# Kernel optimization log

Hardware: AMD Instinct MI355X
Metric: run time of the kernel (lower is better)

The kernel has to match this reference:

```python
import math
import jax
import jax.numpy as jnp
from jax import lax

D_MODEL = 2048
BATCH = 2
SEQ = 8192
DEPTH = 4

N_MIXERS = 3
HEAD_DIM = 128
ROPE_THETA = 10000.0
NORM_EPS = 1e-6
D_FF = 4 * D_MODEL
BAND_BLOCK = 128

NSA_HEADS = D_MODEL // HEAD_DIM
NSA_KV_GROUPS = 4
NSA_REP = NSA_HEADS // NSA_KV_GROUPS
NSA_KV_WIDTH = NSA_KV_GROUPS * HEAD_DIM
CMP_BLOCK = 32
CMP_STRIDE = 16
CMP_HIDDEN = 4 * HEAD_DIM
SEL_BLOCK = 64
SEL_TOPK = 16
NSA_WINDOW = 512
NSA_Q_CHUNK = 64
FORCED_BONUS = 1e9
NSA_IN_WIDTH = NSA_HEADS * HEAD_DIM + 6 * NSA_KV_WIDTH + 3 * NSA_HEADS

DIL_HEADS = D_MODEL // HEAD_DIM
DIL_PATTERNS = ((128, 1), (512, 4), (2048, 16))
DIL_IN_WIDTH = len(DIL_PATTERNS) * 3 * DIL_HEADS * HEAD_DIM

D_RNN = 2688
RNN_BLOCKS = 16
RNN_BLOCK_DIM = D_RNN // RNN_BLOCKS
CONV_WIDTH = 4
LRU_C = 8.0


F32 = jnp.float32


def rmsnorm(x, gain):
    x32 = x.astype(F32)
    return x32 * lax.rsqrt(jnp.mean(x32 * x32, axis=-1, keepdims=True) + NORM_EPS) * gain.astype(F32)


def modulate(x, gain, shift, scale):
    return (rmsnorm(x, gain) * (1.0 + scale.astype(F32)) + shift.astype(F32)).astype(x.dtype)


def rope_tables(seq):
    inv_freq = ROPE_THETA ** (-jnp.arange(0, HEAD_DIM, 2, dtype=F32) / HEAD_DIM)
    ang = jnp.arange(seq, dtype=F32)[:, None] * inv_freq[None, :]
    return jnp.cos(ang), jnp.sin(ang)


def rope(t, cos, sin):
    t1, t2 = jnp.split(t, 2, axis=-1)
    return jnp.concatenate([t1 * cos - t2 * sin, t1 * sin + t2 * cos], axis=-1)


def banded_attention(q, k, v, window, block):
    q, k, v = q.astype(F32), k.astype(F32), v.astype(F32)
    N, G, R, L, dh = q.shape
    blk = min(block, L)
    nb = -(-L // blk)
    lp = nb * blk
    nw = -(-window // blk)
    q = jnp.pad(q, ((0, 0), (0, 0), (0, 0), (0, lp - L), (0, 0)))
    kv_pad = ((0, 0), (0, 0), (nw * blk, lp - L), (0, 0))
    kb = jnp.pad(k, kv_pad).reshape(N, G, nb + nw, blk, dh)
    vb = jnp.pad(v, kv_pad).reshape(N, G, nb + nw, blk, dh)
    kw = jnp.concatenate([kb[:, :, s:s + nb] for s in range(nw + 1)], axis=3)
    vw = jnp.concatenate([vb[:, :, s:s + nb] for s in range(nw + 1)], axis=3)
    qb = q.reshape(N, G, R, nb, blk, dh)
    s = jnp.einsum('ngrbqd,ngbkd->ngrbqk', qb, kw) / math.sqrt(dh)
    qpos = jnp.arange(nb)[:, None] * blk + jnp.arange(blk)[None, :]
    kpos = jnp.arange(nb)[:, None] * blk - nw * blk + jnp.arange((nw + 1) * blk)[None, :]
    diff = qpos[:, :, None] - kpos[:, None, :]
    mask = (diff >= 0) & (diff <= window) & (kpos[:, None, :] >= 0)
    s = jnp.where(mask, s, -jnp.inf)
    m = jnp.max(s, axis=-1, keepdims=True)
    p = jnp.exp(s - m)
    l = jnp.sum(p, axis=-1, keepdims=True)
    out = jnp.einsum('ngrbqk,ngbkd->ngrbqd', p, vw) / l
    lse = (m + jnp.log(l))[..., 0]
    out = out.reshape(N, G, R, lp, dh)[:, :, :, :L]
    lse = lse.reshape(N, G, R, lp)[:, :, :, :L]
    return out, lse


def nsa_mixer(h, w_in, cmp_pe, cmp_w1, cmp_w2, w_out, cos, sin):
    B, S, _ = h.shape
    G, R, dh = NSA_KV_GROUPS, NSA_REP, HEAD_DIM
    scale = 1.0 / math.sqrt(dh)
    hq = NSA_HEADS * dh
    proj = (h @ w_in).astype(F32)
    q = proj[..., :hq].reshape(B, S, G, R, dh).transpose(0, 2, 3, 1, 4)
    kv = proj[..., hq:hq + 6 * NSA_KV_WIDTH].reshape(B, S, 6, G, dh).transpose(2, 0, 3, 1, 4)
    k_cmp, v_cmp, k_sel, v_sel, k_win, v_win = kv[0], kv[1], kv[2], kv[3], kv[4], kv[5]
    gates = jax.nn.sigmoid(proj[..., hq + 6 * NSA_KV_WIDTH:]).reshape(B, S, G, R, 3)
    gates = gates.transpose(4, 0, 2, 3, 1)[..., None]
    q_rot = rope(q, cos, sin)
    k_sel = rope(k_sel, cos, sin)
    k_win = rope(k_win, cos, sin)

    ratio = CMP_BLOCK // CMP_STRIDE
    n_cmp = S // CMP_STRIDE - ratio + 1

    def compress(t, pe, w1, w2):
        pieces = t.reshape(B, G, S // CMP_STRIDE, CMP_STRIDE, dh)
        blocks = jnp.concatenate([pieces[:, :, j:j + n_cmp] for j in range(ratio)], axis=3) + pe.astype(F32)
        flat = blocks.reshape(B, G, n_cmp, CMP_BLOCK * dh)
        return jax.nn.gelu(flat @ w1.astype(F32)) @ w2.astype(F32)

    k_c = compress(k_cmp, cmp_pe[0], cmp_w1[0], cmp_w2[0])
    v_c = compress(v_cmp, cmp_pe[1], cmp_w1[1], cmp_w2[1])
    cmp_start = jnp.arange(n_cmp) * CMP_STRIDE
    cmp_end = cmp_start + CMP_BLOCK - 1

    n_sb = S // SEL_BLOCK
    n_top = min(SEL_TOPK, n_sb)
    sel_ids = jnp.arange(n_sb)
    sel_start = sel_ids * SEL_BLOCK
    overlap = ((cmp_start[:, None] < sel_start[None, :] + SEL_BLOCK)
               & (cmp_start[:, None] + CMP_BLOCK > sel_start[None, :])).astype(F32)
    k_sb = k_sel.reshape(B, G, n_sb, SEL_BLOCK, dh)
    v_sb = v_sel.reshape(B, G, n_sb, SEL_BLOCK, dh)
    gather_blocks = jax.vmap(jax.vmap(lambda blocks, ix: blocks[ix]))

    def chunk(ci):
        start = ci * NSA_Q_CHUNK
        qc = lax.dynamic_slice_in_dim(q, start, NSA_Q_CHUNK, axis=3)
        qrc = lax.dynamic_slice_in_dim(q_rot, start, NSA_Q_CHUNK, axis=3)
        t = start + jnp.arange(NSA_Q_CHUNK)
        s = jnp.einsum('bgrqd,bgnd->bgrqn', qc, k_c) * scale
        s = jnp.where(cmp_end[None, :] <= t[:, None], s, -jnp.inf)
        m = jnp.max(s, axis=-1, keepdims=True)
        m = jnp.where(jnp.isfinite(m), m, 0.0)
        p = jnp.exp(s - m)
        l = jnp.sum(p, axis=-1, keepdims=True)
        p = p / jnp.where(l > 0, l, 1.0)
        o_c = jnp.einsum('bgrqn,bgnd->bgrqd', p, v_c)
        imp = jnp.einsum('bgrqn,nj->bgqj', p, overlap)
        cur = t // SEL_BLOCK
        avail = sel_ids[None, :] <= cur[:, None]
        forced = (sel_ids[None, :] == 0) | (sel_ids[None, :] == cur[:, None]) | (sel_ids[None, :] == cur[:, None] - 1)
        score = jnp.where(avail, imp + FORCED_BONUS * forced, -jnp.inf)
        _, idx = lax.top_k(score, n_top)
        ks = gather_blocks(k_sb, idx)
        vs = gather_blocks(v_sb, idx)
        ss = jnp.einsum('bgrqd,bgqnkd->bgrqnk', qrc, ks) * scale
        kpos = idx[..., None] * SEL_BLOCK + jnp.arange(SEL_BLOCK)
        ok = kpos <= t[:, None, None]
        ss = jnp.where(ok[:, :, None], ss, -jnp.inf)
        ps = jax.nn.softmax(ss.reshape(ss.shape[:4] + (-1,)), axis=-1).reshape(ss.shape)
        o_s = jnp.einsum('bgrqnk,bgqnkd->bgrqd', ps, vs)
        return o_c, o_s

    o_cmp, o_sel = lax.map(chunk, jnp.arange(S // NSA_Q_CHUNK))
    o_cmp = jnp.moveaxis(o_cmp, 0, 3).reshape(B, G, R, S, dh)
    o_sel = jnp.moveaxis(o_sel, 0, 3).reshape(B, G, R, S, dh)
    o_win, _ = banded_attention(q_rot, k_win, v_win, NSA_WINDOW - 1, BAND_BLOCK)
    o = gates[0] * o_cmp + gates[1] * o_sel + gates[2] * o_win
    o = o.transpose(0, 3, 1, 2, 4).reshape(B, S, hq).astype(h.dtype)
    return o @ w_out


def dilated_mixer(h, w_in, w_out, cos, sin):
    B, S, _ = h.shape
    H, dh = DIL_HEADS, HEAD_DIM
    proj = (h @ w_in).astype(F32).reshape(B, S, len(DIL_PATTERNS), 3, H, dh).transpose(2, 3, 0, 4, 1, 5)
    outs, lses = [], []
    for g, (window, dil) in enumerate(DIL_PATTERNS):
        L = S // dil

        def to_residue(t):
            return t.reshape(B, H, L, dil, dh).transpose(0, 1, 3, 2, 4).reshape(B, H * dil, L, dh)

        q = to_residue(rope(proj[g, 0], cos, sin))[:, :, None]
        k = to_residue(rope(proj[g, 1], cos, sin))
        v = to_residue(proj[g, 2])
        o, lse = banded_attention(q, k, v, window // dil, BAND_BLOCK)
        outs.append(o.reshape(B, H, dil, L, dh).transpose(0, 1, 3, 2, 4).reshape(B, H, S, dh))
        lses.append(lse.reshape(B, H, dil, L).transpose(0, 1, 3, 2).reshape(B, H, S))
    wts = jax.nn.softmax(jnp.stack(lses), axis=0)[..., None]
    o = jnp.sum(wts * jnp.stack(outs), axis=0)
    o = o.transpose(0, 2, 1, 3).reshape(B, S, H * dh).astype(h.dtype)
    return o @ w_out


def rglru_mixer(h, w_in, conv_w, conv_b, w_gate, b_gate, lru_lambda, w_out):
    B, S, _ = h.shape
    proj = (h @ w_in).astype(F32)
    y = jax.nn.gelu(proj[..., :D_RNN])
    xr = proj[..., D_RNN:]
    xp = jnp.pad(xr, ((0, 0), (CONV_WIDTH - 1, 0), (0, 0)))
    x = conv_b.astype(F32) + xp[:, 0:S] * conv_w[0].astype(F32)
    for j in range(1, CONV_WIDTH):
        x = x + xp[:, j:j + S] * conv_w[j].astype(F32)
    xb = x.reshape(B, S, RNN_BLOCKS, RNN_BLOCK_DIM)
    gl = jnp.einsum('bsnc,gncd->gbsnd', xb, w_gate.astype(F32)).reshape(2, B, S, D_RNN)
    gl = gl + b_gate.astype(F32)[:, None, None, :]
    r = jax.nn.sigmoid(gl[0])
    i = jax.nn.sigmoid(gl[1])
    log_a = -LRU_C * r * jax.nn.softplus(-lru_lambda.astype(F32))
    a = jnp.exp(log_a)
    b = jnp.sqrt(-jnp.expm1(2.0 * log_a)) * (i * x)

    def combine(left, right):
        a1, b1 = left
        a2, b2 = right
        return a1 * a2, a2 * b1 + b2

    hs = lax.associative_scan(combine, (a, b), axis=1)[1]
    return (hs * y).astype(h.dtype) @ w_out


def sqrelu_mlp(h, w1, w2):
    return jnp.square(jax.nn.relu(h @ w1)) @ w2


def setup_inputs(seed: int = 0) -> dict:
    key = jax.random.key(seed)
    keys = iter(jax.random.split(key, 128))

    def normal(shape, scale):
        return jax.random.normal(next(keys), shape, F32) * scale

    D = D_MODEL
    inp = {'x': normal((BATCH, SEQ, D), 1.0), 'c': normal((BATCH, D), 1.0)}
    for li in range(DEPTH):
        p = 'l%d_' % li
        inp[p + 'w_ada'] = normal((D, 6 * D), 0.5 * D ** -0.5)
        inp[p + 'b_ada'] = normal((6 * D,), 0.02)
        inp[p + 'norm1'] = 1.0 + normal((D,), 0.02)
        kind = li % N_MIXERS
        if kind == 0:
            inp[p + 'w_in'] = normal((D, NSA_IN_WIDTH), D ** -0.5)
            inp[p + 'cmp_pe'] = normal((2, CMP_BLOCK, HEAD_DIM), 0.1)
            inp[p + 'cmp_w1'] = normal((2, CMP_BLOCK * HEAD_DIM, CMP_HIDDEN), (CMP_BLOCK * HEAD_DIM) ** -0.5)
            inp[p + 'cmp_w2'] = normal((2, CMP_HIDDEN, HEAD_DIM), CMP_HIDDEN ** -0.5)
            inp[p + 'w_out'] = normal((NSA_HEADS * HEAD_DIM, D), (NSA_HEADS * HEAD_DIM) ** -0.5)
        elif kind == 1:
            inp[p + 'w_in'] = normal((D, DIL_IN_WIDTH), D ** -0.5)
# ... rest of the reference not shown
```

## Files before the change

kernel.hip:

```cpp
#include <hip/hip_runtime.h>
#include <cstdio>
#include <cstdint>

#define GAS __attribute__((address_space(1)))
#define LAS __attribute__((address_space(3)))
typedef unsigned short bf16;
typedef float f32x4 __attribute__((ext_vector_type(4)));
typedef float f32x2 __attribute__((ext_vector_type(2)));
typedef unsigned u32x4 __attribute__((ext_vector_type(4)));
typedef unsigned u32x2 __attribute__((ext_vector_type(2)));
#define LDS_WAIT() asm volatile("s_waitcnt lgkmcnt(0)" ::: "memory")
__device__ __forceinline__ int fresh_s(int v) { asm volatile("" : "+s"(v)); return v; }
__device__ __forceinline__ int lane_id_asm() { int l; asm volatile("v_mbcnt_lo_u32_b32 %0, -1, 0\n\tv_mbcnt_hi_u32_b32 %0, -1, %0" : "=v"(l)); return l; }

namespace pg8 {
#define PG8_LAS __attribute__((address_space(3)))
typedef unsigned short bf16_t;
typedef short bf16x8 __attribute__((ext_vector_type(8)));
constexpr int BM = 256, BK = 64, HALF = 128, HTB = HALF * BK * 2, STAGE_BYTES = 8 * HTB, NXCD = 8, WGM = 8;
__host__ __device__ __forceinline__ int lds_byte(int r, int c) { const int st = (r >> 4) * 2 + (c >> 5), rr = r & 15, cc = c & 31, ob = rr * 64 + cc * 2; return st * 1024 + (ob ^ (((ob >> 9) & 1) << 5)); }
__host__ __device__ __forceinline__ void stage_rc(int b, int& R, int& C) { const int st = b / 1024, sb = b % 1024, swz = sb ^ (((sb >> 9) & 1) << 5); R = (st >> 1) * 16 + swz / 64; C = (st & 1) * 32 + (swz % 64) / 2; }
__host__ __device__ __forceinline__ int perm32(int rho) { const int n = rho >> 4, i = rho & 15; return 8 * (i >> 2) + 4 * n + (i & 3); }
struct Unit { int pm, pn; };
struct Gemm { const bf16_t* A; const bf16_t* Bt; int M, N, K; int dshA, dshB; };
// ... 780 lines not shown
        __syncthreads();
        stage_load(st, src, 0, tid, false);
#pragma unroll 1
        for (int T = 0; T < NTc; ++T) {
            const int buf = T & 1;
            stage_write(st, lds, buf, tid, false);
            __syncthreads();
            if (T + 1 < NTc) stage_load(st, src, T + 1, tid, false);
            f32x16 p0, p1;
            qk_tile(p0, p1, lds, buf, qf, c32, hi);
            mask_range(p0, p1, 0, qhi - 64 * T, hi);
            float mx = p0[0];
#pragma unroll
            for (int r = 1; r < 16; ++r) mx = fmaxf(mx, p0[r]);
#pragma unroll
            for (int r = 0; r < 16; ++r) mx = fmaxf(mx, p1[r]);
            mx = half_max(mx);
            const float mn = fmaxf(m, mx), alpha = __builtin_amdgcn_exp2f((m - mn) * C2), mnL = -mn * C2; m = mn;
            float ps = 0.f;
#pragma unroll
            for (int r = 0; r < 16; ++r) ps += __builtin_amdgcn_exp2f(fmaf(p0[r], C2, mnL)) + __builtin_amdgcn_exp2f(fmaf(p1[r], C2, mnL));
            l = l * alpha + half_sum(ps);
        }
        const float inv = l > 0.f ? 1.0f / l : 0.f, mnL = -m * C2;
#pragma unroll
        for (int db = 0; db < 4; ++db)
#pragma unroll
            for (int r = 0; r < 16; ++r) o[db][r] = 0.f;
        float carry = 0.f;
        __syncthreads();
        stage_load(st, src, 0, tid, true);
#pragma unroll 1
        for (int T = 0; T < NTc; ++T) {
            const int buf = T & 1;
            stage_write(st, lds, buf, tid, true);
            __syncthreads();
            if (T + 1 < NTc) stage_load(st, src, T + 1, tid, true);
            f32x16 p0, p1; bf16x8 pa[4];
            qk_tile(p0, p1, lds, buf, qf, c32, hi);
            mask_range(p0, p1, 0, qhi - 64 * T, hi);
#pragma unroll
            for (int r = 0; r < 16; ++r) { p0[r] = __builtin_amdgcn_exp2f(fmaf(p0[r], C2, mnL)) * inv; p1[r] = __builtin_amdgcn_exp2f(fmaf(p1[r], C2, mnL)) * inv; }
#pragma unroll
            for (int hf = 0; hf < 2; ++hf) {
                float qs[4], flo[4], fhi[4];
#pragma unroll
                for (int q4 = 0; q4 < 4; ++q4) {
                    const float e0 = hf ? p1[4 * q4] : p0[4 * q4], e1 = hf ? p1[4 * q4 + 1] : p0[4 * q4 + 1], e2 = hf ? p1[4 * q4 + 2] : p0[4 * q4 + 2], e3 = hf ? p1[4 * q4 + 3] : p0[4 * q4 + 3];
                    qs[q4] = (e0 + e1) + (e2 + e3);
                    auto rr = __builtin_amdgcn_permlane32_swap(__float_as_uint(e3), __float_as_uint(e3), false, false);
                    flo[q4] = __uint_as_float(rr[0]); fhi[q4] = __uint_as_float(rr[1]);
                }
#pragma unroll
                for (int q4 = 0; q4 < 4; ++q4) {
                    const float cin = hi ? flo[q4] : (q4 == 0 ? carry : fhi[q4 == 0 ? 0 : q4 - 1]);
                    float v = qs[q4] + cin; v += __shfl_xor(v, 1); v += __shfl_xor(v, 2);
                    if (head == 0) IMP[tl * 128 + 16 * T + 8 * hf + 2 * q4 + hi] = v;
                }
                carry = fhi[3];
            }
            pa[0] = pack8r<0>(p0); pa[1] = pack8r<8>(p0); pa[2] = pack8r<0>(p1); pa[3] = pack8r<8>(p1);
            pv_tile(o, lds, buf, pa, c32, hi);
        }
        NSA_PTRS();
        const float g0 = gp[0];
#pragma unroll
        for (int db = 0; db < 4; ++db)
#pragma unroll
            for (int q4 = 0; q4 < 4; ++q4) { pk[2 * db + (q4 >> 1)][2 * (q4 & 1)] = pk2(o[db][4 * q4] * g0, o[db][4 * q4 + 1] * g0); pk[2 * db + (q4 >> 1)][2 * (q4 & 1) + 1] = pk2(o[db][4 * q4 + 2] * g0, o[db][4 * q4 + 3] * g0); }
    }
    LDS_WAIT();
#ifndef REP_TOPK
#define REP_TOPK 1
#endif
#pragma unroll 1
    for (int rep_ = 0; rep_ < fresh_s(REP_TOPK); ++rep_)
#pragma unroll 1
    for (int tk = 0; tk < 8; ++tk) {
        LAS float* row = IMP + (wave * 8 + tk) * 128;
        const int j0 = lane, j1 = lane + 64;
        const float v0 = row[j0], v1 = row[j1];
        const float val0 = j0 > c ? -INFINITY : ((j0 == 0 || j0 == c || j0 == c - 1) ? 3.0e38f : v0);
        const float val1 = j1 > c ? -INFINITY : ((j1 == c || j1 == c - 1) ? 3.0e38f : v1);
        LDS_WAIT();
        row[j0] = val0; row[j1] = val1;
        LDS_WAIT();
        int cnt0 = 0, cnt1 = 0;
#pragma unroll 4
        for (int i4 = 0; i4 <= (c >> 2); ++i4) {
            const f32x4 x = *(const LAS f32x4*)(row + 4 * i4);
#pragma unroll
            for (int e = 0; e < 4; ++e) { const int i = 4 * i4 + e; cnt0 += (x[e] > val0 || (x[e] == val0 && i < j0)) ? 1 : 0; cnt1 += (x[e] > val1 || (x[e] == val1 && i < j1)) ? 1 : 0; } }
        const unsigned long long m0 = __ballot(j0 <= c && cnt0 < 16), m1 = __ballot(j1 <= c && cnt1 < 16);
        if (lane == 0) { LAS unsigned* mp = MSK + (wave * 8 + tk) * 4; mp[0] = (unsigned)m0; mp[1] = (unsigned)(m0 >> 32); mp[2] = (unsigned)m1; mp[3] = (unsigned)(m1 >> 32); }
    }
    LDS_WAIT();
    { int mr_ = mrow, hq_ = hq; asm volatile("" : "+v"(mr_), "+v"(hq_)); load_q(qf, QR + (size_t)mr_ * 2048 + (unsigned)(hq_ * 128), hi); }
    {
        Msk mk; mk.qlo = 0; mk.qhi = t; mk.sel = MSK + tl * 4;
        #ifdef PROBE_SEL2
        const Src src{KS + (size_t)b * SEQ * 512 + g * 128, 512, VT + (size_t)(g * 128) * LDV + (size_t)b * SEQ, LDV, 1};
#else
        const Src src{KS + (size_t)b * SEQ * 512 + g * 128, 512, VT + (size_t)(g * 128) * LDV + (size_t)b * SEQ, LDV, 0};
#endif
#ifndef REP_SEL
#define REP_SEL 1
#endif
        m = -1e30f; l = 0.f;
#pragma unroll
        for (int db = 0; db < 4; ++db)
#pragma unroll
            for (int r = 0; r < 16; ++r) o[db][r] = 0.f;
#ifdef PROBE_SEL2
        flash_pass(lds, tid, c32, hi, 0, 2 * c + 1, src, mk, qf, m, l, o);
#else
        flash_pass_async(lds, tid, lane, c32, hi, 0, c, src, mk, qf, m, l, o);
#endif
        NSA_PTRS();
        const float sc = gp[1] / l;
#pragma unroll
        for (int db = 0; db < 4; ++db)
#pragma unroll
            for (int q4 = 0; q4 < 4; ++q4) { const unsigned w0 = pk[2 * db + (q4 >> 1)][2 * (q4 & 1)], w1 = pk[2 * db + (q4 >> 1)][2 * (q4 & 1) + 1];
                pk[2 * db + (q4 >> 1)][2 * (q4 & 1)] = pk2(lo_bf(w0) + o[db][4 * q4] * sc, hi_bf(w0) + o[db][4 * q4 + 1] * sc);
                pk[2 * db + (q4 >> 1)][2 * (q4 & 1) + 1] = pk2(lo_bf(w1) + o[db][4 * q4 + 2] * sc, hi_bf(w1) + o[db][4 * q4 + 3] * sc); }
    }
    {
        Msk mk; mk.qlo = t - 511; mk.qhi = t; mk.sel = nullptr;
        const Src src{KW + (size_t)b * SEQ * 512 + g * 128, 512, VT + (size_t)(512 + g * 128) * LDV + (size_t)b * SEQ, LDV, 0};
        m = -1e30f; l = 0.f;
#pragma unroll
        for (int db = 0; db < 4; ++db)
#pragma unroll
            for (int r = 0; r < 16; ++r) o[db][r] = 0.f;
        flash_pass(lds, tid, c32, hi, c >= 8 ? c - 8 : 0, c, src, mk, qf, m, l, o);
        NSA_PTRS();
        const float sc = gp[2] / l;
        bf16* arow = ATT + (size_t)mr_ * 2048 + (unsigned)(hq_ * 128);
#pragma unroll
        for (int db = 0; db < 4; ++db)
#pragma unroll
            for (int qp = 0; qp < 2; ++qp) {
                unsigned f[2][2];
#pragma unroll
                for (int e = 0; e < 2; ++e) { const int q4 = 2 * qp + e; const unsigned w0 = pk[2 * db + qp][2 * e], w1 = pk[2 * db + qp][2 * e + 1];
                    f[e][0] = pk2(lo_bf(w0) + o[db][4 * q4] * sc, hi_bf(w0) + o[db][4 * q4 + 1] * sc); f[e][1] = pk2(lo_bf(w1) + o[db][4 * q4 + 2] * sc, hi_bf(w1) + o[db][4 * q4 + 3] * sc); }
                auto r0 = __builtin_amdgcn_permlane32_swap(f[0][0], f[1][0], false, false); auto r1 = __builtin_amdgcn_permlane32_swap(f[0][1], f[1][1], false, false);
                u32x4 w; w.x = r0[0]; w.y = r1[0]; w.z = r0[1]; w.w = r1[1];
                *(u32x4*)(arow + 32 * db + 16 * qp + 8 * hi) = w; }
    }
#undef NSA_PTRS
}

__device__ __forceinline__ void dil_item(LAS unsigned char* lds, int wave, int lane, int p, int sq, int h, int qb, const bf16* QK, const bf16* VT, float* OACC, float* ML, bf16* ATT) {
    using namespace fa;
    const int tid = wave * 64 + lane, c32 = lane & 31, hi = lane >> 5, dsh = 2 * p, L = SEQ >> dsh;
    const int b = sq >> dsh, r = sq & ((1 << dsh) - 1), q = qb * 256 + wave * 32 + c32, mrow = b * SEQ + (q << dsh) + r;
    const size_t seqbase = (size_t)sq * L;
    bf16x8 qf[8]; f32x16 o[4]; float m = -1e30f, l = 0.f;
    load_q(qf, QK + (seqbase + q) * 4096 + h * 128, hi);
    if (p > 0) {
        const float* op = OACC + (size_t)mrow * 2048 + h * 128;
#pragma unroll
        for (int db = 0; db < 4; ++db)
#pragma unroll
            for (int q4 = 0; q4 < 4; ++q4) { const f32x4 a = *(const f32x4*)(op + 32 * db + 8 * q4 + 4 * hi); o[db][4 * q4] = a[0]; o[db][4 * q4 + 1] = a[1]; o[db][4 * q4 + 2] = a[2]; o[db][4 * q4 + 3] = a[3]; }
        const f32x2 ml = *(const f32x2*)(ML + ((size_t)mrow * 16 + h) * 2); m = ml[0]; l = ml[1];
    } else {
#pragma unroll
        for (int db = 0; db < 4; ++db)
#pragma unroll
            for (int rr = 0; rr < 16; ++rr) o[db][rr] = 0.f;
    }
    Msk mk; mk.qlo = q - 128; mk.qhi = q; mk.sel = nullptr;
    const Src src{QK + seqbase * 4096 + 2048 + h * 128, 4096, VT + (size_t)(h * 128) * LDV + seqbase, LDV, 0};
    flash_pass(lds, tid, c32, hi, qb * 4 >= 2 ? qb * 4 - 2 : 0, qb * 4 + 3, src, mk, qf, m, l, o);
    int mr_ = mrow; asm volatile("" : "+v"(mr_));
    if (p < 2) {
        float* op = OACC + (size_t)mr_ * 2048 + h * 128;
#pragma unroll
        for (int db = 0; db < 4; ++db)
#pragma unroll
            for (int q4 = 0; q4 < 4; ++q4) *(f32x4*)(op + 32 * db + 8 * q4 + 4 * hi) = (f32x4){o[db][4 * q4], o[db][4 * q4 + 1], o[db][4 * q4 + 2], o[db][4 * q4 + 3]};
        if (hi == 0) *(f32x2*)(ML + ((size_t)mr_ * 16 + h) * 2) = (f32x2){m, l};
    } else {
        const float il = 1.0f / l; bf16* arow = ATT + (size_t)mr_ * 2048 + h * 128;
#pragma unroll
        for (int db = 0; db < 4; ++db)
#pragma unroll
            for (int qp = 0; qp < 2; ++qp) {
                unsigned f[2][2];
#pragma unroll
                for (int e = 0; e < 2; ++e) { const int q4 = 2 * qp + e; f[e][0] = pk2(o[db][4 * q4] * il, o[db][4 * q4 + 1] * il); f[e][1] = pk2(o[db][4 * q4 + 2] * il, o[db][4 * q4 + 3] * il); }
                auto r0 = __builtin_amdgcn_permlane32_swap(f[0][0], f[1][0], false, false); auto r1 = __builtin_amdgcn_permlane32_swap(f[0][1], f[1][1], false, false);
                u32x4 w; w.x = r0[0]; w.y = r1[0]; w.z = r0[1]; w.w = r1[1];
                *(u32x4*)(arow + 32 * db + 16 * qp + 8 * hi) = w; }
    }
}

__device__ __forceinline__ void modulate_row(const float* x32, const bf16* x16, const float* gain, const float* shift, const float* scale, bf16* orow, float* frow, int lane) {
    f32x4 v[8]; float ss = 0.f;
    if (x32) {
#pragma unroll
        for (int j = 0; j < 8; ++j) v[j] = *(const f32x4*)(x32 + 4 * lane + 256 * j);
    } else {
        u32x2 w[8];
#pragma unroll
        for (int j = 0; j < 8; ++j) w[j] = *(const u32x2*)(x16 + 4 * lane + 256 * j);
#pragma unroll
        for (int j = 0; j < 8; ++j) v[j] = (f32x4){lo_bf(w[j].x), hi_bf(w[j].x), lo_bf(w[j].y), hi_bf(w[j].y)};
    }
#pragma unroll
    for (int j = 0; j < 8; ++j) ss += (v[j][0] * v[j][0] + v[j][1] * v[j][1]) + (v[j][2] * v[j][2] + v[j][3] * v[j][3]);
    const float rinv = rsqrtf(wave_sum(ss) * (1.0f / D) + NORM_EPS);
#pragma unroll
    for (int j = 0; j < 8; ++j) {
        const int col = 4 * lane + 256 * j;
        const f32x4 gn = *(const f32x4*)(gain + col);
        f32x4 r = v[j] * rinv * gn;
        if (shift) { const f32x4 sh = *(const f32x4*)(shift + col), sc = *(const f32x4*)(scale + col); r = r * (1.0f + sc) + sh;
            u32x2 w; w.x = pk2(r[0], r[1]); w.y = pk2(r[2], r[3]); *(u32x2*)(orow + col) = w; }
        else *(f32x4*)(frow + col) = r;
    }
}

__device__ __forceinline__ unsigned char* wsp_(unsigned char* ws, size_t off) { asm volatile("" : "+s"(off)); return ws + off; }
#define FRESH_IDS() const int wave = fresh_s(wave_s), lane = lane_id_asm(), tid = wave * 64 + lane; (void)tid; \
    const int Gf_ = fresh_s(G), bx_ = fresh_s((int)blockIdx.x); const int gw = bx_ * NWAVES + wave, NGW = Gf_ * NWAVES, gtid = bx_ * NTHREADS + tid, NGT = Gf_ * NTHREADS; \
    LAS float* wl = (LAS float*)(lds + wave * 16384); (void)lane; (void)gw; (void)NGW; (void)gtid; (void)NGT; (void)wl
__global__ void __launch_bounds__(NTHREADS, 2) mega_fwd(Params P) {
    extern __shared__ __attribute__((aligned(16))) unsigned char lds_raw[];
    LAS unsigned char* lds = (LAS unsigned char*)lds_raw;
    volatile LAS unsigned* MISC = (volatile LAS unsigned*)(lds + MISC_OFF);
    const int G = gridDim.x;
    unsigned char* ws = P.ws;
    for (int u = threadIdx.x; u < (LDS_BYTES - RING_BYTES) / 4; u += NTHREADS) ((LAS unsigned*)(lds + RING_BYTES))[u] = 0u;
    __syncthreads();
    const int wave_s = __builtin_amdgcn_readfirstlane(threadIdx.x >> 6);
    XcdBarrier bar = xcd_barrier_post((unsigned*)(ws + WS_CTL) + 4096, MISC + 8); bar.wave = wave_s;
#define GRID_BAR() xcd_barrier(bar)
#define WSP(T, off) ((T*)wsp_(ws, (off)))

    {
        FRESH_IDS();
        float* MODP = WSP(float, WS_MODP); float* COS = WSP(float, WS_COS); float* SIN = WSP(float, WS_SIN); float* BPEP = WSP(float, WS_BPEP); float* LSP = WSP(float, WS_LSP);
        const float* cv = inp(P, IN_C);
        for (int task = gw; task < 4 * 48 * 8; task += NGW) {
            const int kc = task & 7, cg = (task >> 3) % 48, l = task / (8 * 48);
            const float* w = inp(P, layer_base(l)) + (size_t)cg * 256 + lane * 4;
            f32x4 a0 = {0.f, 0.f, 0.f, 0.f}, a1 = {0.f, 0.f, 0.f, 0.f};
#pragma unroll 8
            for (int k = kc * 256; k < kc * 256 + 256; ++k) {
                const float c0 = cv[k], c1 = cv[2048 + k];
                const float s0 = c0 / (1.0f + __expf(-c0)), s1 = c1 / (1.0f + __expf(-c1));
                const f32x4 wv = __builtin_nontemporal_load((const f32x4*)(w + (size_t)k * 12288));
                a0 += s0 * wv; a1 += s1 * wv;
            }
            *(f32x4*)(MODP + ((size_t)((kc * 4 + l) * 2 + 0)) * 12288 + cg * 256 + lane * 4) = a0;
            *(f32x4*)(MODP + ((size_t)((kc * 4 + l) * 2 + 1)) * 12288 + cg * 256 + lane * 4) = a1;
        }
        for (int i = gtid; i < SEQ * 64; i += NGT) {
            const int t = i >> 6, f = i & 63;
            const double invf = exp2(-(double)f * (13.287712379549449 / 64.0));
            const double ang = (double)t * invf;
            const double n = rint(ang * 0.15915494309189535);
            const double r = (ang - n * 6.283185307179586) - n * 2.4492935982947064e-16;
            COS[i] = (float)cos(r); SIN[i] = (float)sin(r);
        }
        for (int task = gw; task < 2 * 2 * 2 * 16; task += NGW) {
            const int kc = task & 15, cg = (task >> 4) & 1, kv = (task >> 5) & 1, slot = task >> 6;
            const int bi = slot == 0 ? 2 : 34;
            const float* pe = inp(P, bi + 4) + kv * 4096; const float* w = inp(P, bi + 5) + (size_t)kv * 4096 * 512 + cg * 256 + lane * 4;
            f32x4 a = {0.f, 0.f, 0.f, 0.f};
#pragma unroll 8
            for (int k = kc * 256; k < kc * 256 + 256; ++k) a += pe[k] * *(const f32x4*)(w + (size_t)k * 512);
            *(f32x4*)(BPEP + (size_t)((kc * 2 + slot) * 2 + kv) * 512 + cg * 256 + lane * 4) = a;
        }
        { const float* lamp = inp(P, 21 + 8);
          for (int i = gtid; i < DRNN; i += NGT) { const double lam = (double)lamp[i]; LSP[i] = (float)(-8.0 * log1p(exp(-lam))); } }
    }
    GRID_BAR();
    {
        FRESH_IDS();
#pragma unroll 1
        for (int jid = 0; jid < NJOBS; ++jid) {
            const Job J = get_job(P, jid);
            const int nitems = (J.K / 64) * (J.n_rows / 32);
            for (int it = gw; it < nitems; it += NGW) conv_item(J, it, wl, lane);
        }
        {
            const float* wg = inp(P, 21 + 6); bf16* WG = WSP(bf16, WS_W) + WE_RG_WG;
            for (long i = gtid; i < (long)5376 * (DRNN / 8); i += NGT) {
                const int row = (int)(i / (DRNN / 8)), k8 = (int)(i % (DRNN / 8)) * 8;
                const int gate = (row >> 7) & 1, ch = (row >> 8) * 128 + (row & 127), nb = ch / 168, dd = ch % 168;
                float v[8];
#pragma unroll
                for (int e = 0; e < 8; ++e) { const int k = k8 + e; v[e] = (k / 168 == nb) ? wg[((size_t)(gate * 16 + nb) * 168 + (k % 168)) * 168 + dd] : 0.f; }
                u32x4 o; o.x = pk2(v[0], v[1]); o.y = pk2(v[2], v[3]); o.z = pk2(v[4], v[5]); o.w = pk2(v[6], v[7]);
                *(u32x4*)(WG + (size_t)row * DRNN + k8) = o;
            }
        }
        {   const float* MODP = WSP(float, WS_MODP); float* MOD = WSP(float, WS_MOD);
#pragma unroll 1
            for (int l = 0; l < 4; ++l) { const float* bias = inp(P, layer_base(l) + 1);
                for (int i = gtid; i < 2 * 12288; i += NGT) {
                    const int col = i % 12288, lb = l * 2 + i / 12288;
                    float a = bias[col];
#pragma unroll
                    for (int kc = 0; kc < 8; ++kc) a += MODP[(size_t)(kc * 8 + lb) * 12288 + col];
                    MOD[(size_t)lb * 12288 + col] = a;
                } }
            const float* BPEP = WSP(float, WS_BPEP); float* BPE = WSP(float, WS_BPE);
            for (int i = gtid; i < 2 * 2 * 512; i += NGT) { float a = 0.f;
#pragma unroll
                for (int kc = 0; kc < 16; ++kc) a += BPEP[(size_t)kc * 2048 + i];
                BPE[i] = a; }
        }
    }
    GRID_BAR();

#pragma unroll 1
    for (int li = 0; li < 4; ++li) {
        const int kind = li % 3, bi = layer_base(li);
        {   FRESH_IDS();
            const float* x32 = li == 0 ? inp(P, IN_X) : (const float*)nullptr; const bf16* XR = WSP(bf16, WS_XR); const float* gain = inp(P, bi + 2);
            const float* modl = WSP(float, WS_MOD) + (size_t)li * 2 * 12288; bf16* HN = WSP(bf16, WS_HN);
            for (int r = gw; r < M; r += NGW) { const int b = r >> 13;
                modulate_row(x32 ? x32 + (size_t)r * D : (const float*)nullptr, XR + (size_t)r * D, gain, modl + (size_t)b * 12288, modl + (size_t)b * 12288 + 2048, HN + (size_t)r * D, nullptr, lane); } }
        GRID_BAR();
        if (kind == 0) {
            const int slot = li == 0 ? 0 : 1;
            {   bf16* wbase = WSP(bf16, WS_W) + (size_t)slot * WE_NSA_SZ;
                pg8::Gemm g{WSP(bf16, WS_HN), wbase + WE_NSA_WIN, M, NSA_N1, D}; pg8::StaticOrder S; S.init(M, NSA_N1, fresh_s(G), fresh_s((int)blockIdx.x));
                EpiNsaIn E{WSP(bf16, NS_Q), WSP(bf16, NS_QR), WSP(bf16, NS_PK), WSP(bf16, NS_PV), WSP(bf16, NS_KS), WSP(bf16, NS_KW), WSP(float, NS_GT), WSP(float, WS_COS), WSP(float, WS_SIN)};
                pg8::gemm_phase<EpiNsaIn, pg8::StaticOrder, true, true>(lds, g, S, E, wave_s); }
            {
                bf16* wbase = WSP(bf16, WS_W) + (size_t)slot * WE_NSA_SZ;
                pg8::Gemm g{wbase + WE_NSA_WIN + (size_t)4352 * D, WSP(bf16, WS_HN), 1024, M, D}; pg8::StaticOrder S; S.init(1024, M, fresh_s(G), fresh_s((int)blockIdx.x));
                EpiBf16<0> E{WSP(bf16, NS_VT), LDV, 0};
                pg8::gemm_phase<EpiBf16<0>, pg8::StaticOrder, true, true>(lds, g, S, E, wave_s); }
            GRID_BAR();
#pragma unroll 1
            for (int kv = 0; kv < 2; ++kv) {
                bf16* wbase = WSP(bf16, WS_W) + (size_t)slot * WE_NSA_SZ;
                pg8::Gemm g{kv ? WSP(bf16, NS_PV) : WSP(bf16, NS_PK), wbase + WE_NSA_W1 + (size_t)kv * 1024 * 2048, 4096, 1024, 2048}; pg8::StaticOrder S; S.init(4096, 1024, fresh_s(G), fresh_s((int)((blockIdx.x + 128 * kv) % G)));
                EpiF32 E{WSP(float, NS_HC) + (size_t)kv * 4096 * 1024, 1024};
                pg8::gemm_phase<EpiF32, pg8::StaticOrder, true, true>(lds, g, S, E, wave_s); }
            {
                bf16* wbase = WSP(bf16, WS_W) + (size_t)slot * WE_NSA_SZ;
                pg8::Gemm g{WSP(bf16, WS_HN), wbase + WE_NSA_WIN + (size_t)4096 * D, M, 256, D}; pg8::StaticOrder S; S.init(M, 256, fresh_s(G), fresh_s((int)((blockIdx.x + 192) % G)));
                EpiGates E{WSP(float, NS_GT)};
                pg8::gemm_phase<EpiGates, pg8::StaticOrder, true, true>(lds, g, S, E, wave_s); }
            GRID_BAR();
            {
                FRESH_IDS();
                const float* w2 = inp(P, bi + 6); const float* bpe = WSP(float, WS_BPE) + slot * 1024; const float* HCb = WSP(float, NS_HC); bf16* KCb = WSP(bf16, NS_KC); bf16* VCt = WSP(bf16, NS_VCT);
                for (int task = gw; task < 2 * 8 * 128; task += NGW) {
                    const int n0 = (task & 127) * 4, bg = (task >> 7) & 7, kv = task >> 10;
                    const float* hrow = HCb + ((size_t)kv * 4096 + bg * 512 + n0) * 1024;
#pragma unroll
                    for (int q = 0; q < 2; ++q) { const int c = lane * 8 + q * 4; const f32x4 pb = *(const f32x4*)(bpe + kv * 512 + c);
                        f32x4 hv[4];
#pragma unroll
                        for (int r = 0; r < 4; ++r) { const f32x4 a = *(const f32x4*)(hrow + (size_t)r * 1024 + c), bb = n0 + r < 511 ? *(const f32x4*)(hrow + (size_t)(r + 1) * 1024 + 512 + c) : (f32x4){0.f, 0.f, 0.f, 0.f};
#pragma unroll
                            for (int e = 0; e < 4; ++e) hv[r][e] = n0 + r < 511 ? gelu_tanh(a[e] + bb[e] + pb[e]) : 0.f; }
#pragma unroll
                        for (int e = 0; e < 4; ++e) *(LAS f32x4*)(wl + (c + e) * 4) = (f32x4){hv[0][e], hv[1][e], hv[2][e], hv[3][e]}; }
                    LDS_WAIT();
                    const float* wp = w2 + (size_t)kv * 512 * 128 + 2 * lane; f32x4 o0 = {0.f, 0.f, 0.f, 0.f}, o1 = {0.f, 0.f, 0.f, 0.f};
#pragma unroll 16
                    for (int c = 0; c < 512; ++c) { const f32x2 wv = *(const f32x2*)(wp + (size_t)c * 128); const f32x4 hv = *(const LAS f32x4*)(wl + c * 4); o0 += hv * wv[0]; o1 += hv * wv[1]; }
                    const int d0 = 2 * lane, d1 = 2 * lane + 1;
                    if (kv == 0) {
#pragma unroll
                        for (int r = 0; r < 4; ++r) { bf16* dst = KCb + ((size_t)bg * 512 + n0 + r) * 128; dst[(d0 & 63) * 2 + (d0 >> 6)] = (bf16)(pk2(o0[r], 0.f) & 0xffffu); dst[(d1 & 63) * 2 + (d1 >> 6)] = (bf16)(pk2(o1[r], 0.f) & 0xffffu); } }
                    else { bf16* dst = VCt + (size_t)bg * 128 * 512 + n0;
                        u32x2 w0; w0.x = pk2(o0[0], o0[1]); w0.y = pk2(o0[2], o0[3]); *(u32x2*)(dst + (size_t)d0 * 512) = w0;
                        u32x2 w1; w1.x = pk2(o1[0], o1[1]); w1.y = pk2(o1[2], o1[3]); *(u32x2*)(dst + (size_t)d1 * 512) = w1; }
                    LDS_WAIT();
                }
            }
            GRID_BAR();
#ifndef REP_NSA
#define REP_NSA 1
#endif
#pragma unroll 1
            for (int rep = 0; rep < fresh_s(REP_NSA); ++rep)
            {   FRESH_IDS();
#pragma unroll 1
                for (int pi = bx_; pi < 512; pi += Gf_) {
                    const int bg = Gf_ == 256 ? (pi & 7) : (pi >> 6), cc = Gf_ == 256 ? ((pi & 255) >> 3) + 32 * (pi >> 8) : (pi & 63);
#pragma unroll 1
                    for (int e = 0; e < 2; ++e)
                        nsa_item(lds, wave, lane, bg >> 2, bg & 3, e ? cc : 127 - cc, WSP(bf16, NS_Q), WSP(bf16, NS_QR), WSP(bf16, NS_KC), WSP(bf16, NS_VCT), WSP(bf16, NS_KS), WSP(bf16, NS_KW),
                                 WSP(bf16, NS_VT), WSP(float, NS_GT), P.out, WSP(bf16, WS_ATT));
                }
                __syncthreads();
            }
            GRID_BAR();
        } else if (kind == 1) {
#pragma unroll 1
            for (int p = 0; p < 3; ++p) {
                {   pg8::Gemm g{WSP(bf16, WS_HN), WSP(bf16, WS_W) + WE_DIL + (size_t)p * 6144 * D, M, 4096, D, 2 * p, 0}; pg8::StaticOrder S; S.init(M, 4096, fresh_s(G), fresh_s((int)blockIdx.x));
                    EpiDilQK E{WSP(bf16, DL_QK) + (size_t)p * M * 4096, WSP(float, WS_COS), WSP(float, WS_SIN), 2 * p};
                    pg8::gemm_phase<EpiDilQK, pg8::StaticOrder, true, true>(lds, g, S, E, wave_s); }
                {   pg8::Gemm g{WSP(bf16, WS_W) + WE_DIL + ((size_t)p * 6144 + 4096) * D, WSP(bf16, WS_HN), 2048, M, D, 0, 2 * p}; pg8::StaticOrder S; S.init(2048, M, fresh_s(G), fresh_s((int)blockIdx.x));
                    EpiBf16<0> E{(bf16*)(WSP(unsigned char, DL_VT) + (size_t)p * DL_VT_STRIDE), LDV, 0};
                    pg8::gemm_phase<EpiBf16<0>, pg8::StaticOrder, true, true>(lds, g, S, E, wave_s); }
            }
            GRID_BAR();
#pragma unroll 1
            for (int p = 0; p < 3; ++p) {
                {   FRESH_IDS();
                    const int dsh = 2 * p, nqb = (SEQ >> dsh) >> 8;
#pragma unroll 1
                    for (int it = bx_; it < 1024; it += Gf_) {
                        const int qb = it % nqb, h = (it / nqb) & 15, sq = it / (nqb * 16);
                        dil_item(lds, wave, lane, p, sq, h, qb, WSP(bf16, DL_QK) + (size_t)p * M * 4096, (const bf16*)(WSP(unsigned char, DL_VT) + (size_t)p * DL_VT_STRIDE), P.out, WSP(float, DL_ML), WSP(bf16, WS_ATT));
                    }
                    __syncthreads();
                }
                GRID_BAR();
            }
        } else {
            {   pg8::Gemm g{WSP(bf16, WS_HN), WSP(bf16, WS_W) + WE_RG, M, RG_N, D}; pg8::StaticOrder S; S.init(M, RG_N, fresh_s(G), fresh_s((int)blockIdx.x));
                EpiBf16<2> E{WSP(bf16, RG_YX), RG_N, 11};
                pg8::gemm_phase<EpiBf16<2>, pg8::StaticOrder, true, true>(lds, g, S, E, wave_s); }
            GRID_BAR();
            {
                FRESH_IDS();
                const float* cw = inp(P, bi + 4); const float* cb = inp(P, bi + 5); const bf16* YX = WSP(bf16, RG_YX); bf16* Xc = WSP(bf16, RG_X);
                for (long i = gtid; i < (long)(M / 4) * (DRNN / 8); i += NGT) {
                    const int r4 = (int)(i / (DRNN / 8)) * 4, c8 = (int)(i % (DRNN / 8)) * 8, t0 = r4 & (SEQ - 1);
                    u32x4 xr[7];
#pragma unroll
                    for (int j = 0; j < 7; ++j) xr[j] = (t0 - 3 + j >= 0) ? *(const u32x4*)(YX + (size_t)(r4 - 3 + j) * RG_N + RG_XOFF + c8) : (u32x4){0u, 0u, 0u, 0u};
                    f32x4 w0[4], w1[4];
#pragma unroll
                    for (int j = 0; j < 4; ++j) { w0[j] = *(const f32x4*)(cw + j * DRNN + c8); w1[j] = *(const f32x4*)(cw + j * DRNN + c8 + 4); }
                    const f32x4 b0 = *(const f32x4*)(cb + c8), b1 = *(const f32x4*)(cb + c8 + 4);
#pragma unroll
                    for (int rr = 0; rr < 4; ++rr) {
                        f32x4 a0 = b0, a1 = b1;
#pragma unroll
                        for (int j = 0; j < 4; ++j) { const u32x4 xw = xr[rr + j];
                            a0 += w0[j] * (f32x4){lo_bf(xw.x), hi_bf(xw.x), lo_bf(xw.y), hi_bf(xw.y)}; a1 += w1[j] * (f32x4){lo_bf(xw.z), hi_bf(xw.z), lo_bf(xw.w), hi_bf(xw.w)}; }
                        u32x4 o; o.x = pk2(a0[0], a0[1]); o.y = pk2(a0[2], a0[3]); o.z = pk2(a1[0], a1[1]); o.w = pk2(a1[2], a1[3]);
                        *(u32x4*)(Xc + (size_t)(r4 + rr) * DRNN + c8) = o;
                    }
                }
            }
            GRID_BAR();
            {   pg8::Gemm g{WSP(bf16, RG_X), WSP(bf16, WS_W) + WE_RG_WG, M, 5376, DRNN}; pg8::GateOrder S; S.init(M, 5376, fresh_s(G), fresh_s((int)blockIdx.x));
                EpiRgGate E{WSP(bf16, RG_X), inp(P, bi + 7), WSP(float, WS_LSP), WSP(unsigned, RG_A)};
                pg8::gemm_phase<EpiRgGate, pg8::GateOrder, true, true>(lds, g, S, E, wave_s); }
            GRID_BAR();
            {
                FRESH_IDS();
                const unsigned* AB = WSP(unsigned, RG_A); float* CA = WSP(float, RG_CA); float* CB = WSP(float, RG_CB);
                for (int task = gw; task < 2 * 128 * 21; task += NGW) {
                    const int cg = task % 21, k = (task / 21) & 127, b = task / (21 * 128), ch = cg * 128 + 2 * lane;
                    const size_t o = (size_t)(b * SEQ + k * 64) * DRNN + ch; f32x2 pa = {1.f, 1.f}, hb = {0.f, 0.f};
#pragma unroll 16
                    for (int s = 0; s < 64; ++s) { const u32x2 w = *(const u32x2*)(AB + o + (size_t)s * DRNN);
                        const f32x2 a = {__builtin_amdgcn_exp2f(lo_bf(w.x)), __builtin_amdgcn_exp2f(lo_bf(w.y))}, bv = {hi_bf(w.x), hi_bf(w.y)}; hb = a * hb + bv; pa = pa * a; }
                    *(f32x2*)(CA + (size_t)(b * 128 + k) * DRNN + ch) = pa; *(f32x2*)(CB + (size_t)(b * 128 + k) * DRNN + ch) = hb;
                } }
            GRID_BAR();
            {   FRESH_IDS();
                const unsigned* AB = WSP(unsigned, RG_A); const float* CA = WSP(float, RG_CA); const float* CB = WSP(float, RG_CB);
                const bf16* YX = WSP(bf16, RG_YX); bf16* ATT = WSP(bf16, WS_ATT);
                for (int task = gw; task < 2 * 128 * 21; task += NGW) {
                    const int cg = task % 21, k = (task / 21) & 127, b = task / (21 * 128), ch = cg * 128 + 2 * lane;
                    f32x2 h = {0.f, 0.f};
                    { const size_t co = (size_t)(b * 128) * DRNN + ch;
#pragma unroll 8
                      for (int kk = 0; kk < k; ++kk) { const f32x2 ca = *(const f32x2*)(CA + co + (size_t)kk * DRNN), cb = *(const f32x2*)(CB + co + (size_t)kk * DRNN); h = ca * h + cb; } }
                    const size_t o = (size_t)(b * SEQ + k * 64) * DRNN + ch; const size_t yo = (size_t)(b * SEQ + k * 64) * RG_N + ch;
#pragma unroll 16
                    for (int s = 0; s < 64; ++s) { const u32x2 w = *(const u32x2*)(AB + o + (size_t)s * DRNN);
                        const f32x2 a = {__builtin_amdgcn_exp2f(lo_bf(w.x)), __builtin_amdgcn_exp2f(lo_bf(w.y))}, bv = {hi_bf(w.x), hi_bf(w.y)};
                        const unsigned yw = *(const unsigned*)(YX + yo + (size_t)s * RG_N);
                        h = a * h + bv;
                        *(unsigned*)(ATT + o + (size_t)s * DRNN) = pk2(h[0] * lo_bf(yw), h[1] * hi_bf(yw)); }
                } }
            GRID_BAR();
        }
        {   const int Kd = kind == 2 ? DRNN : D;
            const bf16* wt = kind == 0 ? WSP(bf16, WS_W) + (size_t)(li == 0 ? 0 : 1) * WE_NSA_SZ + WE_NSA_WOUT : kind == 1 ? WSP(bf16, WS_W) + WE_DIL_WOUT : WSP(bf16, WS_W) + WE_RG_WOUT;
            const float* x32 = li == 0 ? inp(P, IN_X) : (const float*)nullptr;
            pg8::Gemm g{WSP(bf16, WS_ATT), wt, M, D, Kd}; pg8::StaticOrder S; S.init(M, D, fresh_s(G), fresh_s((int)blockIdx.x));
            EpiRes E{x32, WSP(bf16, WS_XR), WSP(bf16, WS_XR), WSP(float, WS_MOD) + (size_t)li * 2 * 12288 + 2 * 2048};
            pg8::gemm_phase<EpiRes, pg8::StaticOrder, true, true>(lds, g, S, E, wave_s); }
        GRID_BAR();
        {   FRESH_IDS();
            const float* gain = inp(P, bi + ff_off(li)); const float* modl = WSP(float, WS_MOD) + (size_t)li * 2 * 12288; bf16* HN = WSP(bf16, WS_HN); const bf16* XR = WSP(bf16, WS_XR);
            for (int r = gw; r < M; r += NGW) { const int b = r >> 13;
                modulate_row(nullptr, XR + (size_t)r * D, gain, modl + (size_t)b * 12288 + 3 * 2048, modl + (size_t)b * 12288 + 4 * 2048, HN + (size_t)r * D, nullptr, lane); } }
        GRID_BAR();
#ifndef REP_FF1
#define REP_FF1 1
#endif
#pragma unroll 1
        for (int rep = 0; rep < fresh_s(REP_FF1); ++rep)
        {   pg8::Gemm g{WSP(bf16, WS_HN), WSP(bf16, WS_W) + WE_FF + (size_t)li * 33554432, M, DFF, D}; pg8::StaticOrder S; S.init(M, DFF, fresh_s(G), fresh_s((int)blockIdx.x));
            EpiBf16<1> E{WSP(bf16, WS_BIG), DFF, 0};
            pg8::gemm_phase<EpiBf16<1>, pg8::StaticOrder, true, true>(lds, g, S, E, wave_s); }
        GRID_BAR();
        {   pg8::Gemm g{WSP(bf16, WS_BIG), WSP(bf16, WS_W) + WE_FF + (size_t)li * 33554432 + 16777216, M, D, DFF}; pg8::StaticOrder S; S.init(M, D, fresh_s(G), fresh_s((int)blockIdx.x));
            EpiRes E{nullptr, WSP(bf16, WS_XR), WSP(bf16, WS_XR), WSP(float, WS_MOD) + (size_t)li * 2 * 12288 + 5 * 2048};
            pg8::gemm_phase<EpiRes, pg8::StaticOrder, true, true>(lds, g, S, E, wave_s); }
        GRID_BAR();
    }
    {   FRESH_IDS();
        const float* gain = inp(P, IN_NORMF); const bf16* XR = WSP(bf16, WS_XR); float* OUT = P.out;
        for (int r = gw; r < M; r += NGW) modulate_row(nullptr, XR + (size_t)r * D, gain, nullptr, nullptr, nullptr, OUT + (size_t)r * D, lane); }
}

extern "C" void kernel_launch(void* const* d_in, const int* in_sizes, int n_in, void* d_out, int out_size, void* d_ws, size_t ws_size, hipStream_t stream) {
    static int grid = 0;
    if (grid == 0) {
        if (n_in != 46 || out_size != M * D || ws_size < WS_END) { fprintf(stderr, "kernel_launch: unexpected shapes (n_in %d out %d ws %zu need %zu)\n", n_in, out_size, ws_size, (size_t)WS_END); grid = -1; return; }
        int dev = 0, cus = 0, per_cu = 0;
        if (hipGetDevice(&dev) != hipSuccess || hipDeviceGetAttribute(&cus, hipDeviceAttributeMultiprocessorCount, dev) != hipSuccess) { grid = -1; return; }
        if (hipFuncSetAttribute((const void*)mega_fwd, hipFuncAttributeMaxDynamicSharedMemorySize, LDS_BYTES) != hipSuccess) { fprintf(stderr, "kernel_launch: hipFuncSetAttribute failed\n"); grid = -1; return; }
        if (hipOccupancyMaxActiveBlocksPerMultiprocessor(&per_cu, (const void*)mega_fwd, NTHREADS, LDS_BYTES) != hipSuccess || per_cu < 1) { fprintf(stderr, "kernel_launch: occupancy query says %d\n", per_cu); }
        (void)hipGetLastError();
        grid = cus;
    }
    if (grid < 0) return;
    if (hipMemsetAsync((char*)d_ws + WS_CTL, 0, CTL_ZERO_BYTES, stream) != hipSuccess) return;
    Params p{};
    for (int i = 0; i < 46; ++i) p.in[i] = (const float*)d_in[i];
    p.out = (float*)d_out; p.ws = (unsigned char*)d_ws;
    hipLaunchKernelGGL(mega_fwd, dim3(grid), dim3(NTHREADS), LDS_BYTES, stream, p);
}
```

Measured before the change: 9.827 ms.

## Merge dilated attention passes via log-sum-exp and split the MLP by batch

The three dilated-attention head-group passes no longer chain an f32 accumulator through global memory. Passes 0 and 1 each write a normalized bf16 partial output plus their own max and sum. Pass 2 merges all three partials with log-sum-exp weights, which removes one grid barrier and halves the accumulator traffic, at some precision cost from the bf16 partials. Separately, the FF1/FF2 GEMM pair now runs per batch half, so the large intermediate is half-sized and more likely to stay in cache, at the cost of two extra grid barriers and smaller GEMM phases.

```diff
diff --git a/kernel.hip b/kernel.hip
--- a/kernel.hip
+++ b/kernel.hip
@@ -956,50 +956,54 @@
 #undef NSA_PTRS
 }
 
-__device__ __forceinline__ void dil_item(LAS unsigned char* lds, int wave, int lane, int p, int sq, int h, int qb, const bf16* QK, const bf16* VT, float* OACC, float* ML, bf16* ATT) {
+__device__ __forceinline__ void dil_item(LAS unsigned char* lds, int wave, int lane, int p, int sq, int h, int qb, const bf16* QK, const bf16* VT, bf16* OB, float* ML, bf16* ATT) {
     using namespace fa;
     const int tid = wave * 64 + lane, c32 = lane & 31, hi = lane >> 5, dsh = 2 * p, L = SEQ >> dsh;
     const int b = sq >> dsh, r = sq & ((1 << dsh) - 1), q = qb * 256 + wave * 32 + c32, mrow = b * SEQ + (q << dsh) + r;
     const size_t seqbase = (size_t)sq * L;
     bf16x8 qf[8]; f32x16 o[4]; float m = -1e30f, l = 0.f;
     load_q(qf, QK + (seqbase + q) * 4096 + h * 128, hi);
-    if (p > 0) {
-        const float* op = OACC + (size_t)mrow * 2048 + h * 128;
-#pragma unroll
-        for (int db = 0; db < 4; ++db)
-#pragma unroll
-            for (int q4 = 0; q4 < 4; ++q4) { const f32x4 a = *(const f32x4*)(op + 32 * db + 8 * q4 + 4 * hi); o[db][4 * q4] = a[0]; o[db][4 * q4 + 1] = a[1]; o[db][4 * q4 + 2] = a[2]; o[db][4 * q4 + 3] = a[3]; }
-        const f32x2 ml = *(const f32x2*)(ML + ((size_t)mrow * 16 + h) * 2); m = ml[0]; l = ml[1];
-    } else {
-#pragma unroll
-        for (int db = 0; db < 4; ++db)
-#pragma unroll
-            for (int rr = 0; rr < 16; ++rr) o[db][rr] = 0.f;
-    }
+#pragma unroll
+    for (int db = 0; db < 4; ++db)
+#pragma unroll
+        for (int rr = 0; rr < 16; ++rr) o[db][rr] = 0.f;
     Msk mk; mk.qlo = q - 128; mk.qhi = q; mk.sel = nullptr;
     const Src src{QK + seqbase * 4096 + 2048 + h * 128, 4096, VT + (size_t)(h * 128) * LDV + seqbase, LDV, 0};
     flash_pass(lds, tid, c32, hi, qb * 4 >= 2 ? qb * 4 - 2 : 0, qb * 4 + 3, src, mk, qf, m, l, o);
     int mr_ = mrow; asm volatile("" : "+v"(mr_));
-    if (p < 2) {
-        float* op = OACC + (size_t)mr_ * 2048 + h * 128;
-#pragma unroll
-        for (int db = 0; db < 4; ++db)
-#pragma unroll
-            for (int q4 = 0; q4 < 4; ++q4) *(f32x4*)(op + 32 * db + 8 * q4 + 4 * hi) = (f32x4){o[db][4 * q4], o[db][4 * q4 + 1], o[db][4 * q4 + 2], o[db][4 * q4 + 3]};
-        if (hi == 0) *(f32x2*)(ML + ((size_t)mr_ * 16 + h) * 2) = (f32x2){m, l};
-    } else {
-        const float il = 1.0f / l; bf16* arow = ATT + (size_t)mr_ * 2048 + h * 128;
-#pragma unroll
-        for (int db = 0; db < 4; ++db)
-#pragma unroll
-            for (int qp = 0; qp < 2; ++qp) {
-                unsigned f[2][2];
-#pragma unroll
-                for (int e = 0; e < 2; ++e) { const int q4 = 2 * qp + e; f[e][0] = pk2(o[db][4 * q4] * il, o[db][4 * q4 + 1] * il); f[e][1] = pk2(o[db][4 * q4 + 2] * il, o[db][4 * q4 + 3] * il); }
-                auto r0 = __builtin_amdgcn_permlane32_swap(f[0][0], f[1][0], false, false); auto r1 = __builtin_amdgcn_permlane32_swap(f[0][1], f[1][1], false, false);
-                u32x4 w; w.x = r0[0]; w.y = r1[0]; w.z = r0[1]; w.w = r1[1];
-                *(u32x4*)(arow + 32 * db + 16 * qp + 8 * hi) = w; }
-    }
+    float sc2 = 1.0f / l, u0 = 0.f, u1 = 0.f;
+    const bf16* ob0 = OB + (size_t)mr_ * 2048 + h * 128; const bf16* ob1 = ob0 + (size_t)M * 2048;
+    if (p == 2) {
+        const f32x2 ml0 = *(const f32x2*)(ML + ((size_t)mr_ * 16 + h) * 2), ml1 = *(const f32x2*)(ML + (size_t)M * 32 + ((size_t)mr_ * 16 + h) * 2);
+        const float Mx = fmaxf(fmaxf(ml0[0], ml1[0]), m);
+        u0 = ml0[1] * __builtin_amdgcn_exp2f((ml0[0] - Mx) * C2); u1 = ml1[1] * __builtin_amdgcn_exp2f((ml1[0] - Mx) * C2);
+        const float e2 = __builtin_amdgcn_exp2f((m - Mx) * C2), iw = 1.0f / (u0 + u1 + l * e2);
+        sc2 = e2 * iw; u0 *= iw; u1 *= iw;
+    }
+    bf16* orow = (p == 2 ? ATT : OB + (size_t)p * M * 2048) + (size_t)mr_ * 2048 + h * 128;
+#pragma unroll
+    for (int db = 0; db < 4; ++db)
+#pragma unroll
+        for (int qp = 0; qp < 2; ++qp) {
+            f32x4 v[2];
+#pragma unroll
+            for (int e = 0; e < 2; ++e) { const int q4 = 2 * qp + e; v[e] = (f32x4){o[db][4 * q4] * sc2, o[db][4 * q4 + 1] * sc2, o[db][4 * q4 + 2] * sc2, o[db][4 * q4 + 3] * sc2}; }
+            if (p == 2) {
+                const u32x4 w0 = *(const u32x4*)(ob0 + 32 * db + 16 * qp + 8 * hi), w1 = *(const u32x4*)(ob1 + 32 * db + 16 * qp + 8 * hi);
+                auto a0 = __builtin_amdgcn_permlane32_swap(w0.x, w0.z, false, false); auto a1 = __builtin_amdgcn_permlane32_swap(w0.y, w0.w, false, false);
+                auto b0 = __builtin_amdgcn_permlane32_swap(w1.x, w1.z, false, false); auto b1 = __builtin_amdgcn_permlane32_swap(w1.y, w1.w, false, false);
+#pragma unroll
+                for (int e = 0; e < 2; ++e) {
+                    v[e][0] += u0 * lo_bf(a0[e]) + u1 * lo_bf(b0[e]); v[e][1] += u0 * hi_bf(a0[e]) + u1 * hi_bf(b0[e]);
+                    v[e][2] += u0 * lo_bf(a1[e]) + u1 * lo_bf(b1[e]); v[e][3] += u0 * hi_bf(a1[e]) + u1 * hi_bf(b1[e]); }
+            }
+            unsigned f[2][2];
+#pragma unroll
+            for (int e = 0; e < 2; ++e) { f[e][0] = pk2(v[e][0], v[e][1]); f[e][1] = pk2(v[e][2], v[e][3]); }
+            auto r0 = __builtin_amdgcn_permlane32_swap(f[0][0], f[1][0], false, false); auto r1 = __builtin_amdgcn_permlane32_swap(f[0][1], f[1][1], false, false);
+            u32x4 w; w.x = r0[0]; w.y = r1[0]; w.z = r0[1]; w.w = r1[1];
+            *(u32x4*)(orow + 32 * db + 16 * qp + 8 * hi) = w; }
+    if (p < 2 && hi == 0) *(f32x2*)(ML + (size_t)p * M * 32 + ((size_t)mr_ * 16 + h) * 2) = (f32x2){m, l};
 }
 
 __device__ __forceinline__ void modulate_row(const float* x32, const bf16* x16, const float* gain, const float* shift, const float* scale, bf16* orow, float* frow, int lane) {
@@ -1221,11 +1225,11 @@
 #pragma unroll 1
                     for (int it = bx_; it < 1024; it += Gf_) {
                         const int qb = it % nqb, h = (it / nqb) & 15, sq = it / (nqb * 16);
-                        dil_item(lds, wave, lane, p, sq, h, qb, WSP(bf16, DL_QK) + (size_t)p * M * 4096, (const bf16*)(WSP(unsigned char, DL_VT) + (size_t)p * DL_VT_STRIDE), P.out, WSP(float, DL_ML), WSP(bf16, WS_ATT));
+                        dil_item(lds, wave, lane, p, sq, h, qb, WSP(bf16, DL_QK) + (size_t)p * M * 4096, (const bf16*)(WSP(unsigned char, DL_VT) + (size_t)p * DL_VT_STRIDE), (bf16*)P.out, WSP(float, DL_ML), WSP(bf16, WS_ATT));
                     }
                     __syncthreads();
                 }
-                GRID_BAR();
+                if (p >= 1) GRID_BAR();
             }
         } else {
             {   pg8::Gemm g{WSP(bf16, WS_HN), WSP(bf16, WS_W) + WE_RG, M, RG_N, D}; pg8::StaticOrder S; S.init(M, RG_N, fresh_s(G), fresh_s((int)blockIdx.x));
@@ -1303,19 +1307,17 @@
             for (int r = gw; r < M; r += NGW) { const int b = r >> 13;
                 modulate_row(nullptr, XR + (size_t)r * D, gain, modl + (size_t)b * 12288 + 3 * 2048, modl + (size_t)b * 12288 + 4 * 2048, HN + (size_t)r * D, nullptr, lane); } }
         GRID_BAR();
-#ifndef REP_FF1
-#define REP_FF1 1
-#endif
-#pragma unroll 1
-        for (int rep = 0; rep < fresh_s(REP_FF1); ++rep)
-        {   pg8::Gemm g{WSP(bf16, WS_HN), WSP(bf16, WS_W) + WE_FF + (size_t)li * 33554432, M, DFF, D}; pg8::StaticOrder S; S.init(M, DFF, fresh_s(G), fresh_s((int)blockIdx.x));
-            EpiBf16<1> E{WSP(bf16, WS_BIG), DFF, 0};
-            pg8::gemm_phase<EpiBf16<1>, pg8::StaticOrder, true, true>(lds, g, S, E, wave_s); }
-        GRID_BAR();
-        {   pg8::Gemm g{WSP(bf16, WS_BIG), WSP(bf16, WS_W) + WE_FF + (size_t)li * 33554432 + 16777216, M, D, DFF}; pg8::StaticOrder S; S.init(M, D, fresh_s(G), fresh_s((int)blockIdx.x));
-            EpiRes E{nullptr, WSP(bf16, WS_XR), WSP(bf16, WS_XR), WSP(float, WS_MOD) + (size_t)li * 2 * 12288 + 5 * 2048};
-            pg8::gemm_phase<EpiRes, pg8::StaticOrder, true, true>(lds, g, S, E, wave_s); }
-        GRID_BAR();
+#pragma unroll 1
+        for (int hfm = 0; hfm < 2; ++hfm) {
+            {   pg8::Gemm g{WSP(bf16, WS_HN) + (size_t)hfm * 8192 * D, WSP(bf16, WS_W) + WE_FF + (size_t)li * 33554432, M / 2, DFF, D}; pg8::StaticOrder S; S.init(M / 2, DFF, fresh_s(G), fresh_s((int)blockIdx.x));
+                EpiBf16<1> E{WSP(bf16, WS_BIG), DFF, 0};
+                pg8::gemm_phase<EpiBf16<1>, pg8::StaticOrder, true, true>(lds, g, S, E, wave_s); }
+            GRID_BAR();
+            {   pg8::Gemm g{WSP(bf16, WS_BIG), WSP(bf16, WS_W) + WE_FF + (size_t)li * 33554432 + 16777216, M / 2, D, DFF}; pg8::StaticOrder S; S.init(M / 2, D, fresh_s(G), fresh_s((int)blockIdx.x));
+                EpiRes E{nullptr, WSP(bf16, WS_XR) + (size_t)hfm * 8192 * D, WSP(bf16, WS_XR) + (size_t)hfm * 8192 * D, WSP(float, WS_MOD) + (size_t)li * 2 * 12288 + 5 * 2048 + (size_t)hfm * 12288};
+                pg8::gemm_phase<EpiRes, pg8::StaticOrder, true, true>(lds, g, S, E, wave_s); }
+            GRID_BAR();
+        }
     }
     {   FRESH_IDS();
         const float* gain = inp(P, IN_NORMF); const bf16* XR = WSP(bf16, WS_XR); float* OUT = P.out;
```

Result: no change. 9.766 ms (-0.6%).
